# Optimization experiments

Hardware: AMD Instinct MI355X
Metric: run time of the kernel (lower is better)

The kernel has to match this reference:

```python
"""One inference step of a one-layer hybrid decoder with parallel GLA and RetNet branches.

Each layer (post-norm, DeepNorm residual scaling, adaLN conditioning):
  shift, scale, gate = split(c @ w_ada + b_ada)
  h = x * (1 + scale) + shift
  single combined input projection h @ w_in -> columns for
    GLA:    q, k (4 heads x 128), v, silu-gate z (4 heads x 256), low-rank forget input (16)
    RetNet: q, k (4 heads x 256), v, silu-gate z (4 heads x 512)
    merge gates: one D_MODEL-wide sigmoid gate per branch
  GLA branch: S_t = diag(alpha_t) S_{t-1} + k_t^T v_t, o_t = q_t S_t, alpha_t = sigmoid(lowrank(h))^(1/16),
              chunked exactly (per-token causal), per-head RMSNorm, times silu(z)
  RetNet branch: rotary (xPos-style rotation) on q, k; S_t = gamma_h S_{t-1} + k_t^T v_t, o_t = q_t S_t,
              chunkwise-recurrent form, per-head GroupNorm, times silu(z)
  each branch projected to D_MODEL, merged with its sigmoid gate, one output projection
  x <- LayerNorm(alpha * x + gate * out)

Inputs:
  x_prompt (BATCH, SEQ, D_MODEL), x_sample (DEC_BATCH, DEC_SEQ, D_MODEL)
  state_gla (DEPTH, DEC_BATCH, GLA_HEADS, GLA_DK, GLA_DV)  recurrent GLA state after PAST_LEN tokens
  state_ret (DEPTH, DEC_BATCH, RET_HEADS, RET_DK, RET_DV)  recurrent retention state after PAST_LEN tokens
  c_prompt (BATCH, D_MODEL), c_sample (DEC_BATCH, D_MODEL), then per-layer weights (leading DEPTH axis).
Outputs (tuple):
  y_prompt (BATCH, SEQ, D_MODEL)
  y_sample (DEC_BATCH, DEC_SEQ, D_MODEL)
  state_gla_prompt (DEPTH, BATCH, GLA_HEADS, GLA_DK, GLA_DV)
  state_ret_prompt (DEPTH, BATCH, RET_HEADS, RET_DK, RET_DV)
  state_gla_sample (DEPTH, DEC_BATCH, GLA_HEADS, GLA_DK, GLA_DV)
  state_ret_sample (DEPTH, DEC_BATCH, RET_HEADS, RET_DK, RET_DV)
"""
import math
import jax
import jax.numpy as jnp
from jax import lax
import numpy as np

D_MODEL = 1024
BATCH = 8
SEQ = 2048
DEPTH = 1
DEC_BATCH = 128
DEC_SEQ = 4
PAST_LEN = 16384

GLA_HEADS = 4
GLA_DK = D_MODEL // 8
GLA_DV = D_MODEL // 4
GLA_LOWRANK = 16
GLA_TAU = 16.0
GLA_CHUNK = 16
RET_HEADS = 4
RET_DK = D_MODEL // 4
RET_DV = D_MODEL // 2
RET_CHUNK = 128
ROPE_BASE = 10000.0

GK = GLA_HEADS * GLA_DK
GV = GLA_HEADS * GLA_DV
RK = RET_HEADS * RET_DK
RV = RET_HEADS * RET_DV
IN_SIZES = (GK, GK, GV, GV, GLA_LOWRANK, RK, RK, RV, RV, D_MODEL, D_MODEL)
D_IN = 2 * GK + 2 * GV + GLA_LOWRANK + 2 * RK + 2 * RV + 2 * D_MODEL

DEEPNORM_ALPHA = (2.0 * DEPTH) ** 0.25
DEEPNORM_BETA = (8.0 * DEPTH) ** -0.25
LN_EPS = 1e-5
HEAD_NORM_EPS = 1e-5


F32 = jnp.float32


def _split_in(p):
    cuts = [int(c) for c in np.cumsum(IN_SIZES)[:-1]]
    return jnp.split(p, cuts, axis=-1)


def _layernorm(x, g, b):
    x32 = x.astype(F32)
    mu = jnp.mean(x32, -1, keepdims=True)
    var = jnp.mean(jnp.square(x32 - mu), -1, keepdims=True)
    return ((x32 - mu) * lax.rsqrt(var + LN_EPS)).astype(x.dtype) * g + b


def _head_rmsnorm(o):
    B, T, H, DV = o.shape
    o = o * lax.rsqrt(jnp.mean(jnp.square(o), -1, keepdims=True) + HEAD_NORM_EPS)
    return o.reshape(B, T, H * DV)


def _head_groupnorm(o):
    B, T, H, DV = o.shape
    mu = jnp.mean(o, -1, keepdims=True)
    var = jnp.mean(jnp.square(o - mu), -1, keepdims=True)
    return ((o - mu) * lax.rsqrt(var + HEAD_NORM_EPS)).reshape(B, T, H * DV)


def _rotary(x, pos):
    half = x.shape[-1] // 2
    inv_freq = ROPE_BASE ** (-jnp.arange(half, dtype=F32) / half)
    ang = pos.astype(F32)[:, None] * inv_freq[None, :]
    cos = jnp.cos(ang)[None, :, None, :]
    sin = jnp.sin(ang)[None, :, None, :]
    x32 = x.astype(F32)
    x1, x2 = x32[..., :half], x32[..., half:]
    return jnp.concatenate([x1 * cos - x2 * sin, x1 * sin + x2 * cos], axis=-1)


def _to_chunks(a, L):
    B, T, H, d = a.shape
    return a.astype(F32).reshape(B, T // L, L, H, d).transpose(1, 0, 3, 2, 4)


def _from_chunks(o):
    N, B, H, L, d = o.shape
    return o.transpose(1, 0, 3, 2, 4).reshape(B, N * L, H, d)


def _gla(q, k, v, log_alpha, s0):
    """Gated linear attention, exact chunked form of the per-token recurrence.
    q, k, log_alpha: (B, T, H, dk); v: (B, T, H, dv); s0: (B, H, dk, dv)."""
    T = q.shape[1]
    L = math.gcd(T, GLA_CHUNK)
    causal = jnp.tril(jnp.ones((L, L), dtype=bool))

    def step(S, inp):
        qc, kc, vc, gc = inp
        b = jnp.cumsum(gc, axis=2)
        q_dec = qc * jnp.exp(b)
        k_dec = kc * jnp.exp(-b)
        A = jnp.where(causal, jnp.einsum('bhtd,bhsd->bhts', q_dec, k_dec), 0.0)
        o = jnp.einsum('bhtd,bhdv->bhtv', q_dec, S) + jnp.einsum('bhts,bhsv->bhtv', A, vc)
        b_last = b[:, :, -1:, :]
        S_new = jnp.exp(b_last[:, :, 0, :])[..., None] * S + jnp.einsum(
            'bhsd,bhsv->bhdv', kc * jnp.exp(b_last - b), vc)
        return S_new, o

    S, o = lax.scan(step, s0.astype(F32),
                    (_to_chunks(q, L), _to_chunks(k, L), _to_chunks(v, L), _to_chunks(log_alpha, L)))
    return _from_chunks(o), S


def _retention(q, k, v, s0):
    """Multi-scale retention, chunkwise-recurrent form.
    q, k: (B, T, H, dk); v: (B, T, H, dv); s0: (B, H, dk, dv)."""
    T, H = q.shape[1], q.shape[2]
    L = math.gcd(T, RET_CHUNK)
    log_gamma = jnp.log1p(-jnp.exp2(-5.0 - jnp.arange(H, dtype=F32)))
    idx = jnp.arange(L, dtype=F32)
    diff = idx[:, None] - idx[None, :]
    decay_intra = jnp.where(diff[None] >= 0, jnp.exp(jnp.maximum(diff, 0.0)[None] * log_gamma[:, None, None]), 0.0)
    decay_read = jnp.exp((idx + 1.0)[None, :] * log_gamma[:, None])
    decay_write = jnp.exp((L - 1.0 - idx)[None, :] * log_gamma[:, None])
    decay_chunk = jnp.exp(L * log_gamma)

    def step(S, inp):
        qc, kc, vc = inp
        A = jnp.einsum('bhtd,bhsd->bhts', qc, kc) * decay_intra
        o = jnp.einsum('bhts,bhsv->bhtv', A, vc) + jnp.einsum(
            'bhtd,bhdv->bhtv', qc, S) * decay_read[None, :, :, None]
        S_new = decay_chunk[None, :, None, None] * S + jnp.einsum(
            'bhsd,bhsv->bhdv', kc * decay_write[None, :, :, None], vc)
        return S_new, o

    S, o = lax.scan(step, s0.astype(F32), (_to_chunks(q, L), _to_chunks(k, L), _to_chunks(v, L)))
    return _from_chunks(o), S


def _layer(x, c, s_gla, s_ret, pos, w_ada, b_ada, w_in, w_lr2, b_lr2, gla_norm_g, ret_norm_g,
           w_branch_gla, w_branch_ret, w_out, ln_g, ln_b):
    B, T, _ = x.shape
    shift, scale, gate = jnp.split(c @ w_ada + b_ada, 3, axis=-1)
    h = x * (1.0 + scale[:, None, :]) + shift[:, None, :]
    qg, kg, vg, zg, lr, qr, kr, vr, zr, mg, mr = _split_in(h @ w_in)

    log_alpha = jax.nn.log_sigmoid((lr @ w_lr2 + b_lr2).astype(F32)) / GLA_TAU
    o_g, s_gla_new = _gla(qg.reshape(B, T, GLA_HEADS, GLA_DK) * (GLA_DK ** -0.5),
                          kg.reshape(B, T, GLA_HEADS, GLA_DK),
                          vg.reshape(B, T, GLA_HEADS, GLA_DV),
                          log_alpha.reshape(B, T, GLA_HEADS, GLA_DK), s_gla)
    o_g = _head_rmsnorm(o_g).astype(x.dtype) * gla_norm_g * jax.nn.silu(zg)

    o_r, s_ret_new = _retention(_rotary(qr.reshape(B, T, RET_HEADS, RET_DK), pos),
                                _rotary(kr.reshape(B, T, RET_HEADS, RET_DK), pos) * (RET_DK ** -0.5),
                                vr.reshape(B, T, RET_HEADS, RET_DV), s_ret)
    o_r = _head_groupnorm(o_r).astype(x.dtype) * ret_norm_g * jax.nn.silu(zr)

    merged = jax.nn.sigmoid(mg) * (o_g @ w_branch_gla) + jax.nn.sigmoid(mr) * (o_r @ w_branch_ret)
    y = _layernorm(DEEPNORM_ALPHA * x + gate[:, None, :] * (merged @ w_out), ln_g, ln_b)
    return y, s_gla_new.astype(s_gla.dtype), s_ret_new.astype(s_ret.dtype)


def setup_inputs(seed: int = 0) -> dict:
    key = jax.random.key(seed)
    ks = jax.random.split(key, 20)
    nrm = jax.random.normal
    col_scale = jnp.concatenate([
        jnp.full((s,), sc, dtype=F32) for s, sc in zip(
            IN_SIZES, (1.0, 1.0, DEEPNORM_BETA, 1.0, 1.0, 1.0, 1.0, DEEPNORM_BETA, 1.0, 1.0, 1.0))])
    return {
        'x_prompt': nrm(ks[0], (BATCH, SEQ, D_MODEL), F32),
        'x_sample': nrm(ks[1], (DEC_BATCH, DEC_SEQ, D_MODEL), F32),
        'state_gla': 0.1 * nrm(ks[2], (DEPTH, DEC_BATCH, GLA_HEADS, GLA_DK, GLA_DV), F32),
        'state_ret': 0.1 * nrm(ks[3], (DEPTH, DEC_BATCH, RET_HEADS, RET_DK, RET_DV), F32),
        'c_prompt': nrm(ks[4], (BATCH, D_MODEL), F32),
        'c_sample': nrm(ks[5], (DEC_BATCH, D_MODEL), F32),
        'w_ada': 0.5 * D_MODEL ** -0.5 * nrm(ks[6], (DEPTH, D_MODEL, 3 * D_MODEL), F32),
        'b_ada': 0.02 * nrm(ks[7], (DEPTH, 3 * D_MODEL), F32),
        'w_in': D_MODEL ** -0.5 * nrm(ks[8], (DEPTH, D_MODEL, D_IN), F32) * col_scale,
        'w_lr2': GLA_LOWRANK ** -0.5 * nrm(ks[9], (DEPTH, GLA_LOWRANK, GK), F32),
        'b_lr2': 0.1 * nrm(ks[10], (DEPTH, GK), F32),
        'gla_norm_g': 1.0 + 0.02 * nrm(ks[11], (DEPTH, GV), F32),
        'ret_norm_g': 1.0 + 0.02 * nrm(ks[12], (DEPTH, RV), F32),
        'w_branch_gla': DEEPNORM_BETA * GV ** -0.5 * nrm(ks[13], (DEPTH, GV, D_MODEL), F32),
        'w_branch_ret': DEEPNORM_BETA * RV ** -0.5 * nrm(ks[14], (DEPTH, RV, D_MODEL), F32),
        'w_out': DEEPNORM_BETA * D_MODEL ** -0.5 * nrm(ks[15], (DEPTH, D_MODEL, D_MODEL), F32),
        'ln_g': 1.0 + 0.02 * nrm(ks[16], (DEPTH, D_MODEL), F32),
        'ln_b': 0.02 * nrm(ks[17], (DEPTH, D_MODEL), F32),
    }


def reference(x_prompt, x_sample, state_gla, state_ret, c_prompt, c_sample, w_ada, b_ada, w_in,
              w_lr2, b_lr2, gla_norm_g, ret_norm_g, w_branch_gla, w_branch_ret, w_out, ln_g, ln_b):
    n_prompt, t_prompt = x_prompt.shape[0], x_prompt.shape[1]
    pos_prompt = jnp.arange(t_prompt, dtype=jnp.int32)
    pos_sample = PAST_LEN + jnp.arange(x_sample.shape[1], dtype=jnp.int32)
    y_p, y_s = x_prompt, x_sample
    gla_p, ret_p, gla_s, ret_s = [], [], [], []
    for l in range(DEPTH):
        weights = (w_ada[l], b_ada[l], w_in[l], w_lr2[l], b_lr2[l], gla_norm_g[l], ret_norm_g[l],
                   w_branch_gla[l], w_branch_ret[l], w_out[l], ln_g[l], ln_b[l])
        zero_gla = jnp.zeros((n_prompt, GLA_HEADS, GLA_DK, GLA_DV), x_prompt.dtype)
        zero_ret = jnp.zeros((n_prompt, RET_HEADS, RET_DK, RET_DV), x_prompt.dtype)
        y_p, sg_p, sr_p = _layer(y_p, c_prompt, zero_gla, zero_ret, pos_prompt, *weights)
        y_s, sg_s, sr_s = _layer(y_s, c_sample, state_gla[l], state_ret[l], pos_sample, *weights)
        gla_p.append(sg_p)
        ret_p.append(sr_p)
        gla_s.append(sg_s)
        ret_s.append(sr_s)
    return (y_p, y_s, jnp.stack(gla_p), jnp.stack(ret_p), jnp.stack(gla_s), jnp.stack(ret_s))
```

## Files before the change

### kernel.hip

```cpp
#include <hip/hip_runtime.h>
#include <cstdio>
#include <cstdint>
#include <cstring>

#define LAS __attribute__((address_space(3)))
#define DI __device__ __forceinline__
typedef unsigned short bf16_t;
typedef short bf16x8 __attribute__((ext_vector_type(8)));
typedef float f32x4 __attribute__((ext_vector_type(4)));
typedef unsigned u32x4 __attribute__((ext_vector_type(4)));
typedef unsigned u32x2 __attribute__((ext_vector_type(2)));

constexpr int DM = 1024;
constexpr int NTP = 16384, NTS = 512, NTOK = NTP + NTS, TP = 2048;
constexpr int NB_P = 8, NB_S = 128;
constexpr int PW = 11264;
constexpr int NIN = 11520;
constexpr int C_QG = 0, C_KG = 512, C_VG = 1024, C_ZG = 2048, C_QR = 3072, C_KR = 4096, C_VR = 5120, C_ZR = 7168, C_MG = 9216, C_MR = 10240;
constexpr int UW = 3072;
constexpr int CH = 64;
constexpr int NCHP = NTP / CH;
constexpr float LN_EPS = 1e-5f, HN_EPS = 1e-5f;
constexpr float DN_ALPHA = 1.189207115002721f;

// ... 394 lines not shown
    __syncthreads();
    {
        const float* wada = p.in[6]; const float* bada = p.in[7];
        float* ADA = (float*)(ws + WS_ADA);
        LAS float* cs = (LAS float*)lds;
        LAS float* red = (LAS float*)(lds + 65536);
        for (int task = bx; task < 9 * 48; task += G) {
            const int rg = task / 48, cb = task % 48, r0 = rg * 16, j0 = cb * 64;
            __syncthreads();
            for (int i = tid; i < 16 * 256; i += 512) { const int r = r0 + (i >> 8), k = (i & 255) * 4;
                f32x4 v = (f32x4){0.f, 0.f, 0.f, 0.f}; if (r < 136) v = r < NB_P ? *(const f32x4*)(p.in[4] + (size_t)r * 1024 + k) : *(const f32x4*)(p.in[5] + (size_t)(r - NB_P) * 1024 + k);
                *(LAS f32x4*)(cs + (i >> 8) * 1024 + k) = v; }
            __syncthreads();
            float a[16];
#pragma unroll
            for (int r = 0; r < 16; ++r) a[r] = 0.f;
            const int kbeg = wave * 128;
            for (int kb2 = kbeg; kb2 < kbeg + 128; kb2 += 32) {
                float wv[32];
#pragma unroll
                for (int q = 0; q < 32; ++q) wv[q] = wada[(size_t)(kb2 + q) * 3072 + j0 + lane];
#pragma unroll
                for (int q = 0; q < 32; q += 4) {
#pragma unroll
                    for (int r = 0; r < 16; ++r) { const f32x4 cv = *(const LAS f32x4*)(cs + r * 1024 + kb2 + q);
                        a[r] += cv[0] * wv[q] + cv[1] * wv[q + 1] + cv[2] * wv[q + 2] + cv[3] * wv[q + 3]; }
                    asm volatile("" ::: "memory");
                }
            }
#pragma unroll
            for (int r = 0; r < 16; ++r) red[(wave * 16 + r) * 64 + lane] = a[r];
            __syncthreads();
            for (int i = tid; i < 16 * 64; i += 512) { const int r = i >> 6, j = i & 63; float s = 0.f;
#pragma unroll
                for (int w = 0; w < 8; ++w) s += red[(w * 16 + r) * 64 + j];
                if (r0 + r < 136) ADA[(size_t)(r0 + r) * 3072 + j0 + j] = s + bada[j0 + j]; }
        }
        __syncthreads();
    }
}

DI void phase1(const Params& p) {
    const int tid = threadIdx.x, lane = tid & 63, wave = tid >> 6;
    const int gw = blockIdx.x * 8 + wave, NGW = gridDim.x * 8;
    const float* ADA = (const float*)(p.ws + WS_ADA); bf16_t* H = (bf16_t*)(p.ws + WS_H);
    for (int row = gw; row < NTOK; row += NGW) {
        const float* xr = row < NTP ? p.in[0] + (size_t)row * DM : p.in[1] + (size_t)(row - NTP) * DM;
        const int bidx = row < NTP ? (row >> 11) : (NB_P + ((row - NTP) >> 2));
        const float* ar = ADA + (size_t)bidx * 3072;
#pragma unroll
        for (int j = 0; j < 4; ++j) { const int c = 4 * lane + 256 * j;
            const f32x4 xv = *(const f32x4*)(xr + c), sh = *(const f32x4*)(ar + c), sc = *(const f32x4*)(ar + 1024 + c);
            const f32x4 hv = xv * (sc + 1.0f) + sh;
            u32x2 w; w.x = pk2(hv[0], hv[1]); w.y = pk2(hv[2], hv[3]);
            *(u32x2*)(H + (size_t)row * DM + c) = w; }
    }
}

DI void phase3(const Params& p, LAS unsigned char* lds) {
    const int tid = threadIdx.x;
    bf16_t* P = (bf16_t*)(p.ws + WS_P); const float* LR = (const float*)(p.ws + WS_LR); float* LAM = (float*)(p.ws + WS_LAM);
    const float* wl = p.in[9]; const float* bl = p.in[10];
    LAS float* lrs = (LAS float*)lds;
    LAS float* ebuf = (LAS float*)(lds + 4096);
    float w[16];
#pragma unroll
    for (int j = 0; j < 16; ++j) w[j] = wl[j * 512 + tid];
    const float bias = bl[tid];
    for (int item = blockIdx.x; item < NCHP + NB_S; item += gridDim.x) {
        const int tok0 = item < NCHP ? item * CH : NTP + (item - NCHP) * 4;
        const int nt = item < NCHP ? CH : 4;
        __syncthreads();
        for (int i = tid; i < nt * 16; i += 512) lrs[i] = LR[(size_t)tok0 * 16 + i];
        __syncthreads();
        float bc = 0.f;
        for (int t = 0; t < nt; ++t) {
            float x = bias;
#pragma unroll
            for (int j = 0; j < 16; j += 4) { const f32x4 l4 = *(const LAS f32x4*)(lrs + t * 16 + j); x += l4[0] * w[j] + l4[1] * w[j + 1] + l4[2] * w[j + 2] + l4[3] * w[j + 3]; }
            const float ls = fminf(x, 0.f) - log1pf(expf(-fabsf(x)));
            bc += ls * 0.0625f;
            ebuf[t * 512 + tid] = expf(bc);
        }
        LAM[(size_t)item * 512 + tid] = expf(bc);
        __syncthreads();
        for (int it = tid; it < nt * 64; it += 512) {
            const int t = it >> 6, c8 = (it & 63) * 8;
            bf16_t* pr = P + (size_t)(tok0 + t) * PW;
            const u32x4 qv = *(const u32x4*)(pr + C_QG + c8), kv = *(const u32x4*)(pr + C_KG + c8);
            const f32x4 e0 = *(const LAS f32x4*)(ebuf + t * 512 + c8), e1 = *(const LAS f32x4*)(ebuf + t * 512 + c8 + 4);
            const float ev[8] = {e0[0], e0[1], e0[2], e0[3], e1[0], e1[1], e1[2], e1[3]};
            const unsigned qw[4] = {qv.x, qv.y, qv.z, qv.w}, kw[4] = {kv.x, kv.y, kv.z, kv.w}; unsigned qo[4], ko[4];
#pragma unroll
            for (int j = 0; j < 4; ++j) {
                const float ea = ev[2 * j], eb = ev[2 * j + 1];
                qo[j] = pk2(bflo(qw[j]) * ea * 0.08838834764831845f, bfhi(qw[j]) * eb * 0.08838834764831845f);
                ko[j] = pk2(bflo(kw[j]) / ea, bfhi(kw[j]) / eb);
            }
            u32x4 o; o.x = qo[0]; o.y = qo[1]; o.z = qo[2]; o.w = qo[3]; *(u32x4*)(pr + C_QG + c8) = o;
            o.x = ko[0]; o.y = ko[1]; o.z = ko[2]; o.w = ko[3]; *(u32x4*)(pr + C_KG + c8) = o;
        }
    }
}

template <int RS> DI int imgaddr(int row, int col) {
    const int swz = RS == 128 ? ((row >> 1) & 7) : (row & 15);
    return row * RS + ((((col >> 3) ^ swz)) << 4) + ((col & 7) << 1);
}
template <int RS> DI bf16x8 frag(const LAS unsigned char* base, int rb, int ks, int lane) {
    return *(const LAS bf16x8*)(base + imgaddr<RS>(16 * rb + (lane & 15), 32 * ks + 8 * (lane >> 4)));
}
#define MFMA16(a, b, c) __builtin_amdgcn_mfma_f32_16x16x32_bf16((a), (b), (c), 0, 0, 0)

template <int DK, bool RET>
DI void prompt_task(const Params& p, LAS unsigned char* lds, int b, int h, int slice) {
    constexpr int RSQ = DK * 2;
    constexpr int OFF_Q = 0, OFF_K = 64 * RSQ, OFF_KT = 2 * 64 * RSQ, OFF_VT = OFF_KT + DK * 128, OFF_P = OFF_VT + 8192, OFF_S = OFF_P + 8192;
    constexpr int CPR = DK / 8;
    constexpr int NQ = 64 * CPR / 512;
    constexpr int NDB = DK / 128;
    constexpr int DV = RET ? 512 : 256;
    const int tid = threadIdx.x, lane = tid & 63, w = __builtin_amdgcn_readfirstlane(tid >> 6), r = lane & 15, g = lane >> 4;
    const bf16_t* P = (const bf16_t*)(p.ws + WS_P);
    bf16_t* O = (bf16_t*)(p.ws + WS_O); float* STAT = (float*)(p.ws + WS_STAT); const float* LAM = (const float*)(p.ws + WS_LAM);
    const int colQ = (RET ? C_QR : C_QG) + h * DK, colK = (RET ? C_KR : C_KG) + h * DK, colV = (RET ? C_VR : C_VG) + h * DV + slice * 64;
    const int ocol = (RET ? 1024 : 0) + h * DV + slice * 64;
    const int headidx = RET ? 4 + h : h;
    const float l2g = RET ? __log2f(1.0f - exp2f(-5.0f - (float)h)) : 0.f;
    const float gC = RET ? exp2f((float)CH * l2g) : 1.f;

    f32x4 accS[NDB][4];
#pragma unroll
    for (int j = 0; j < NDB; ++j)
#pragma unroll
        for (int v = 0; v < 4; ++v) accS[j][v] = (f32x4){0.f, 0.f, 0.f, 0.f};
    __syncthreads();
    for (int i = tid; i < 64 * RSQ / 16; i += 512) *(LAS u32x4*)(lds + OFF_S + i * 16) = (u32x4){0u, 0u, 0u, 0u};

    constexpr int NKI = 32 * CPR / 512;
    u32x4 rq[NQ], rk[NKI][2], rv[2];
    unsigned pfv = 0u, pfacc = 0u;
    const int vsp = tid & 31, vch = tid >> 5;
    rv[0] = (u32x4){0u, 0u, 0u, 0u}; rv[1] = rv[0];
    {
        const size_t tok0 = (size_t)b * TP;
#pragma unroll
        for (int i = 0; i < NQ; ++i) { const int id = tid + 512 * i, row = id / CPR, ch = id % CPR; rq[i] = *(const u32x4*)(P + (tok0 + row) * PW + colQ + ch * 8); }
#pragma unroll
        for (int j = 0; j < NKI; ++j) { const int id = tid + 512 * j, sp = id & 31, ch = id >> 5;
            rk[j][0] = *(const u32x4*)(P + (tok0 + 2 * sp) * PW + colK + ch * 8); rk[j][1] = *(const u32x4*)(P + (tok0 + 2 * sp + 1) * PW + colK + ch * 8); }
        if (tid < 256) { rv[0] = *(const u32x4*)(P + (tok0 + 2 * vsp) * PW + colV + vch * 8); rv[1] = *(const u32x4*)(P + (tok0 + 2 * vsp + 1) * PW + colV + vch * 8); }
    }
    for (int c = 0; c < TP / CH; ++c) {
        const size_t tok0 = (size_t)b * TP + (size_t)c * CH;
#pragma unroll
        for (int i = 0; i < NQ; ++i) { const int id = tid + 512 * i, row = id / CPR, ch = id % CPR; *(LAS u32x4*)(lds + OFF_Q + imgaddr<RSQ>(row, ch * 8)) = rq[i]; }
#pragma unroll
        for (int j = 0; j < NKI; ++j) { const int id = tid + 512 * j, sp = id & 31, ch = id >> 5;
            *(LAS u32x4*)(lds + OFF_K + imgaddr<RSQ>(2 * sp, ch * 8)) = rk[j][0];
            *(LAS u32x4*)(lds + OFF_K + imgaddr<RSQ>(2 * sp + 1, ch * 8)) = rk[j][1];
            const unsigned k0[4] = {rk[j][0].x, rk[j][0].y, rk[j][0].z, rk[j][0].w}, k1[4] = {rk[j][1].x, rk[j][1].y, rk[j][1].z, rk[j][1].w};
#pragma unroll
            for (int e = 0; e < 8; ++e) { const unsigned lo = (k0[e >> 1] >> ((e & 1) * 16)) & 0xffffu, hi = (k1[e >> 1] >> ((e & 1) * 16)) & 0xffffu;
                *(LAS unsigned*)(lds + OFF_KT + imgaddr<128>(ch * 8 + e, 2 * sp)) = lo | (hi << 16); }
        }
        if (tid < 256) { const unsigned v0[4] = {rv[0].x, rv[0].y, rv[0].z, rv[0].w}, v1[4] = {rv[1].x, rv[1].y, rv[1].z, rv[1].w};
#pragma unroll
            for (int e = 0; e < 8; ++e) { const unsigned lo = (v0[e >> 1] >> ((e & 1) * 16)) & 0xffffu, hi = (v1[e >> 1] >> ((e & 1) * 16)) & 0xffffu;
                *(LAS unsigned*)(lds + OFF_VT + imgaddr<128>(vch * 8 + e, 2 * vsp)) = lo | (hi << 16); } }
        __syncthreads();
        pfacc ^= pfv;
        if (c + 2 < TP / CH) {
            const size_t t2 = tok0 + 2 * CH;
            constexpr int NSL = RET ? 8 : 4, LPR = DK / 64  , NLN = 2 * 64 * LPR / NSL  ;
            if (tid < NLN) { const int line = tid * NSL + slice, which = line / (64 * LPR), row = (line % (64 * LPR)) / LPR, seg = line % LPR;
                pfv = *(const unsigned*)(P + (t2 + row) * PW + (which ? colK : colQ) + seg * 64); }
            else if (tid >= 256 && tid < 320) pfv = *(const unsigned*)(P + (t2 + (tid - 256)) * PW + colV);
        }
        if (c + 1 < TP / CH) {
            const size_t tn = tok0 + CH;
#pragma unroll
            for (int i = 0; i < NQ; ++i) { const int id = tid + 512 * i, row = id / CPR, ch = id % CPR; rq[i] = *(const u32x4*)(P + (tn + row) * PW + colQ + ch * 8); }
#pragma unroll
            for (int j = 0; j < NKI; ++j) { const int id = tid + 512 * j, sp = id & 31, ch = id >> 5;
                rk[j][0] = *(const u32x4*)(P + (tn + 2 * sp) * PW + colK + ch * 8); rk[j][1] = *(const u32x4*)(P + (tn + 2 * sp + 1) * PW + colK + ch * 8); }
            if (tid < 256) { rv[0] = *(const u32x4*)(P + (tn + 2 * vsp) * PW + colV + vch * 8); rv[1] = *(const u32x4*)(P + (tn + 2 * vsp + 1) * PW + colV + vch * 8); }
        }
        {
            const int tb = w & 3, sh = w >> 2;
            f32x4 a1[2]; a1[0] = (f32x4){0.f, 0.f, 0.f, 0.f}; a1[1] = a1[0];
            if (!(sh == 1 && tb < 2)) {
#pragma unroll 4
                for (int ks = 0; ks < DK / 32; ++ks) {
                    const bf16x8 qB = frag<RSQ>(lds + OFF_Q, tb, ks, lane);
                    const bf16x8 k0 = frag<RSQ>(lds + OFF_K, 2 * sh, ks, lane), k1 = frag<RSQ>(lds + OFF_K, 2 * sh + 1, ks, lane);
                    a1[0] = MFMA16(k0, qB, a1[0]); a1[1] = MFMA16(k1, qB, a1[1]);
                }
            }
#pragma unroll
            for (int i = 0; i < 2; ++i) { const int t = 16 * tb + r, s0 = 16 * (2 * sh + i) + 4 * g;
                const float e0 = (s0 + 0 <= t) ? a1[i][0] : 0.f, e1 = (s0 + 1 <= t) ? a1[i][1] : 0.f, e2 = (s0 + 2 <= t) ? a1[i][2] : 0.f, e3 = (s0 + 3 <= t) ? a1[i][3] : 0.f;
                u32x2 pw; pw.x = pk2(e0, e1); pw.y = pk2(e2, e3);
                *(LAS u32x2*)(lds + OFF_P + imgaddr<128>(t, s0)) = pw; }
        }
        __syncthreads();
        {
            const int tb = w & 3, vb0 = 2 * (w >> 2);
            f32x4 a2[2]; a2[0] = (f32x4){0.f, 0.f, 0.f, 0.f}; a2[1] = a2[0];
#pragma unroll
            for (int ks = 0; ks < 2; ++ks) {
                const bf16x8 pB = frag<128>(lds + OFF_P, tb, ks, lane);
#pragma unroll
                for (int i = 0; i < 2; ++i) { const bf16x8 vA = frag<128>(lds + OFF_VT, vb0 + i, ks, lane); a2[i] = MFMA16(vA, pB, a2[i]); }
            }
#pragma unroll 4
            for (int ks = 0; ks < DK / 32; ++ks) {
                const bf16x8 qB = frag<RSQ>(lds + OFF_Q, tb, ks, lane);
#pragma unroll
                for (int i = 0; i < 2; ++i) { const bf16x8 sA = frag<RSQ>(lds + OFF_S, vb0 + i, ks, lane); a2[i] = MFMA16(sA, qB, a2[i]); }
            }
            const int tl = 16 * tb + r; const size_t token = tok0 + tl;
            const float sc = RET ? exp2f((float)(tl + 1) * l2g) : 1.f;
            float s1 = 0.f, s2 = 0.f;
#pragma unroll
            for (int i = 0; i < 2; ++i) { a2[i] = a2[i] * sc;
                s1 += (a2[i][0] + a2[i][1]) + (a2[i][2] + a2[i][3]);
                s2 += (a2[i][0] * a2[i][0] + a2[i][1] * a2[i][1]) + (a2[i][2] * a2[i][2] + a2[i][3] * a2[i][3]);
                u32x2 ow; ow.x = pk2(a2[i][0], a2[i][1]); ow.y = pk2(a2[i][2], a2[i][3]);
                *(u32x2*)(O + token * UW + ocol + 16 * (vb0 + i) + 4 * g) = ow; }
            s1 += __shfl_xor(s1, 16); s1 += __shfl_xor(s1, 32); s2 += __shfl_xor(s2, 16); s2 += __shfl_xor(s2, 32);
            if (g == 0) { float* so = STAT + ((token * 8 + headidx) * 16 + slice * 2 + (w >> 2)) * 2; so[0] = s1; so[1] = s2; }
        }
        {
#pragma unroll
            for (int ks = 0; ks < 2; ++ks) {
                bf16x8 vB[4];
#pragma unroll
                for (int v = 0; v < 4; ++v) vB[v] = frag<128>(lds + OFF_VT, v, ks, lane);
#pragma unroll
                for (int j = 0; j < NDB; ++j) { const bf16x8 kA = frag<128>(lds + OFF_KT, w * NDB + j, ks, lane);
#pragma unroll
                    for (int v = 0; v < 4; ++v) accS[j][v] = MFMA16(kA, vB[v], accS[j][v]); }
            }
#pragma unroll
            for (int j = 0; j < NDB; ++j) {
                f32x4 lam;
                if (RET) lam = (f32x4){gC, gC, gC, gC};
                else lam = *(const f32x4*)(LAM + (size_t)(b * (TP / CH) + c) * 512 + h * 128 + 16 * (w * NDB + j) + 4 * g);
#pragma unroll
                for (int v = 0; v < 4; ++v) accS[j][v] = accS[j][v] * lam;
            }
        }
        __syncthreads();
#pragma unroll
        for (int j = 0; j < NDB; ++j)
#pragma unroll
            for (int v = 0; v < 4; ++v) { u32x2 sw; sw.x = pk2(accS[j][v][0], accS[j][v][1]); sw.y = pk2(accS[j][v][2], accS[j][v][3]);
                *(LAS u32x2*)(lds + OFF_S + imgaddr<RSQ>(16 * v + r, 16 * (w * NDB + j) + 4 * g)) = sw; }
    }
    pfacc ^= pfv;
    if (pfacc == 0x9e3779b9u) ((unsigned*)(p.ws + WS_CTL))[8] = pfacc;
    float* So = p.out + (RET ? OUT_SRP : OUT_SGP) + ((size_t)(b * 4 + h) * DK) * DV + slice * 64;
#pragma unroll
    for (int j = 0; j < NDB; ++j)
#pragma unroll
        for (int v = 0; v < 4; ++v)
#pragma unroll
            for (int e = 0; e < 4; ++e) So[(size_t)(16 * (w * NDB + j) + 4 * g + e) * DV + 16 * v + r] = accS[j][v][e];
}

template <int DK, bool RET>
DI void sample_task(const Params& p, LAS unsigned char* lds, int b, int h) {
    constexpr int DV = RET ? 512 : 256;
    constexpr int NCG = DV / 4;
    constexpr int NRG = 512 / NCG;
    constexpr int RPT = DK / NRG;
    const int tid = threadIdx.x, lane = tid & 63, w = tid >> 6;
    const bf16_t* P = (const bf16_t*)(p.ws + WS_P); bf16_t* U = (bf16_t*)(p.ws + WS_U); const float* LAM = (const float*)(p.ws + WS_LAM);
    const int colQ = (RET ? C_QR : C_QG) + h * DK, colK = (RET ? C_KR : C_KG) + h * DK, colV = (RET ? C_VR : C_VG) + h * DV, colZ = (RET ? C_ZR : C_ZG) + h * DV;
    const int ucol = (RET ? 1024 : 0) + h * DV;
    const size_t tok0 = (size_t)NTP + (size_t)b * 4;
    const float l2g = RET ? __log2f(1.0f - exp2f(-5.0f - (float)h)) : 0.f;
    LAS float* qs = (LAS float*)lds;
    LAS float* ks = qs + 4 * DK;
    LAS float* lam = ks + 4 * DK;
    LAS float* am = lam + DK;
    LAS float* st = am + 16;
    LAS float* red = (LAS float*)(lds + 16384);
    __syncthreads();
    for (int i = tid; i < 4 * DK; i += 512) { const int t = i / DK, d = i % DK;
        qs[i] = bf1(P[(tok0 + t) * PW + colQ + d]); ks[i] = bf1(P[(tok0 + t) * PW + colK + d]); }
    for (int i = tid; i < DK; i += 512) lam[i] = RET ? exp2f(4.0f * l2g) : LAM[(size_t)(NCHP + b) * 512 + h * 128 + i];
    __syncthreads();
    for (int pr = w; pr < 16; pr += 8) { const int t = pr >> 2, s = pr & 3; float a = 0.f;
        for (int d = lane; d < DK; d += 64) a += qs[t * DK + d] * ks[s * DK + d];
        a = wave_sum(a); if (lane == 0) am[pr] = (s <= t) ? a : 0.f; }
    const int cg = tid % NCG, rg = tid / NCG;
    f32x4 vv[4], oo[4];
#pragma unroll
    for (int t = 0; t < 4; ++t) { const u32x2 x = *(const u32x2*)(P + (tok0 + t) * PW + colV + 4 * cg);
        vv[t] = (f32x4){bflo(x.x), bfhi(x.x), bflo(x.y), bfhi(x.y)}; oo[t] = (f32x4){0.f, 0.f, 0.f, 0.f}; }
    const float* S0 = p.in[RET ? 3 : 2] + ((size_t)(b * 4 + h) * DK) * DV + 4 * cg;
    float* S1 = p.out + (RET ? OUT_SRS : OUT_SGS) + ((size_t)(b * 4 + h) * DK) * DV + 4 * cg;
#pragma unroll 8
    for (int i = 0; i < RPT; ++i) {
        const int d = rg + NRG * i;
        const f32x4 s0 = *(const f32x4*)(S0 + (size_t)d * DV);
        f32x4 n = s0;
#pragma unroll
        for (int t = 0; t < 4; ++t) { n += vv[t] * ks[t * DK + d]; oo[t] += s0 * qs[t * DK + d]; }
        *(f32x4*)(S1 + (size_t)d * DV) = n * lam[d];
    }
#pragma unroll
    for (int t = 0; t < 4; ++t) *(LAS f32x4*)(red + ((rg * 4 + t) * DV + 4 * cg)) = oo[t];
    __syncthreads();
    const int ft = tid / NCG, fcg = tid % NCG; const bool fin = tid < 4 * NCG;
    f32x4 o = (f32x4){0.f, 0.f, 0.f, 0.f};
    if (fin) {
#pragma unroll
        for (int q = 0; q < NRG; ++q) o += *(const LAS f32x4*)(red + ((q * 4 + ft) * DV + 4 * fcg));
#pragma unroll
        for (int s = 0; s < 4; ++s) o += vv[s] * am[ft * 4 + s];
        if (RET) o = o * exp2f((float)(ft + 1) * l2g);
        float s1 = (o[0] + o[1]) + (o[2] + o[3]), s2 = (o[0] * o[0] + o[1] * o[1]) + (o[2] * o[2] + o[3] * o[3]);
        s1 = wave_sum(s1); s2 = wave_sum(s2);
        if (lane == 0) { st[w * 2] = s1; st[w * 2 + 1] = s2; }
    }
    __syncthreads();
    if (fin) {
        constexpr int WPT = NCG / 64;
        float s1 = 0.f, s2 = 0.f;
#pragma unroll
        for (int q = 0; q < WPT; ++q) { s1 += st[(ft * WPT + q) * 2]; s2 += st[(ft * WPT + q) * 2 + 1]; }
        float mu = 0.f, rstd;
        if (RET) { mu = s1 * (1.0f / DV); rstd = rsqrtf(fmaxf(s2 * (1.0f / DV) - mu * mu, 0.f) + HN_EPS); }
        else rstd = rsqrtf(s2 * (1.0f / DV) + HN_EPS);
        const float* gn = p.in[RET ? 12 : 11] + h * DV + 4 * fcg;
        const f32x4 gv = *(const f32x4*)gn;
        const u32x2 zx = *(const u32x2*)(P + (tok0 + ft) * PW + colZ + 4 * fcg);
        const f32x4 z = (f32x4){bflo(zx.x), bfhi(zx.x), bflo(zx.y), bfhi(zx.y)};
        f32x4 u;
#pragma unroll
        for (int e = 0; e < 4; ++e) u[e] = (o[e] - mu) * rstd * gv[e] * siluf_(z[e]);
        u32x2 uw; uw.x = pk2(u[0], u[1]); uw.y = pk2(u[2], u[3]);
        *(u32x2*)(U + (tok0 + ft) * UW + ucol + 4 * fcg) = uw;
    }
}

#ifndef SQUOTA
#define SQUOTA 6
#endif
DI void phase4(const Params& p, LAS unsigned char* lds) {
    const int bx = blockIdx.x;
    volatile LAS unsigned* MISC = (volatile LAS unsigned*)(lds + LDS_MISC);
#ifndef REP4
#define REP4 0
#endif
    unsigned* qctr = (unsigned*)(p.ws + WS_CTL) + 64;
#define SAMPLE_PULL(quota) do { for (int _n = 0; _n < (quota); ++_n) { \
        __syncthreads(); \
        if (threadIdx.x == 0) MISC[4] = __hip_atomic_fetch_add(qctr, 1u, __ATOMIC_RELAXED, __HIP_MEMORY_SCOPE_AGENT); \
        __syncthreads(); \
        const int _t = (int)MISC[4]; \
        if (_t >= 1024) break; \
        if (_t < 512) sample_task<256, true>(p, lds, _t >> 2, _t & 3); \
        else sample_task<128, false>(p, lds, (_t - 512) >> 2, _t & 3); } } while (0)
    if (gridDim.x == 256) {
        const int xcd = bx & 7, i = bx >> 3;
        const int grp = xcd * 4 + (i >> 3);
        const int gt = (xcd & 3) * 32 + i;
        if (xcd < 4) {
            prompt_task<256, true>(p, lds, grp >> 2, grp & 3, i & 7);
            prompt_task<128, false>(p, lds, gt >> 4, (gt >> 2) & 3, gt & 3);
            SAMPLE_PULL(1024);
        } else {
            SAMPLE_PULL(SQUOTA);
            prompt_task<256, true>(p, lds, grp >> 2, grp & 3, i & 7);
            SAMPLE_PULL(1024);
        }
    } else {
        for (int t = bx; t < 256; t += gridDim.x) prompt_task<256, true>(p, lds, t >> 5, (t >> 3) & 3, t & 7);
        for (int t = bx; t < 128; t += gridDim.x) prompt_task<128, false>(p, lds, t >> 4, (t >> 2) & 3, t & 3);
        SAMPLE_PULL(1024);
    }
}

template <int K, int KB  >
DI void tail_mma(const bf16_t* __restrict__ Arow, const bf16_t* __restrict__ Wrow, f32x4& acc) {
    for (int k0 = 0; k0 < K; k0 += 32 * KB) {
        bf16x8 a[KB], w[KB];
#pragma unroll
        for (int j = 0; j < KB; ++j) { a[j] = *(const bf16x8*)(Arow + k0 + 32 * j); w[j] = *(const bf16x8*)(Wrow + k0 + 32 * j); }
#pragma unroll
        for (int j = 0; j < KB; ++j) acc = MFMA16(w[j], a[j], acc);
    }
}
DI void tail_branch(const Params& p) {
    const int lane = threadIdx.x & 63, r = lane & 15, g = lane >> 4;
    const int gw = blockIdx.x * 8 + (threadIdx.x >> 6), NGW = gridDim.x * 8;
    const bf16_t* U = (const bf16_t*)(p.ws + WS_U); const bf16_t* W = (const bf16_t*)(p.ws + WS_WBR); const bf16_t* P = (const bf16_t*)(p.ws + WS_P); bf16_t* MRG = (bf16_t*)(p.ws + WS_MRG);
    for (int tile = gw; tile < 32 * 64; tile += NGW) {
        const int t0 = NTP + (tile >> 6) * 16, n0 = (tile & 63) * 16;
        const bf16_t* Ar = U + (size_t)(t0 + r) * UW + 8 * g; const bf16_t* Wr = W + (size_t)(n0 + r) * UW + 8 * g;
        f32x4 acc = (f32x4){0.f, 0.f, 0.f, 0.f};
        tail_mma<1024, 8>(Ar, Wr, acc);
        const u32x2 gq = *(const u32x2*)(P + (size_t)(t0 + r) * PW + C_MG + n0 + 4 * g), rq = *(const u32x2*)(P + (size_t)(t0 + r) * PW + C_MR + n0 + 4 * g);
        const float mg[4] = {bflo(gq.x), bfhi(gq.x), bflo(gq.y), bfhi(gq.y)};
        float mr[4] = {bflo(rq.x), bfhi(rq.x), bflo(rq.y), bfhi(rq.y)};
#pragma unroll
        for (int e = 0; e < 4; ++e) { mr[e] = fmaxf(mr[e], -60.f); acc[e] *= (1.0f + __expf(-mr[e])) / (1.0f + __expf(-mg[e])); }
        tail_mma<2048, 8>(Ar + 1024, Wr + 1024, acc);
        u32x2 o; o.x = pk2(acc[0] * sigmoidf_(mr[0]), acc[1] * sigmoidf_(mr[1])); o.y = pk2(acc[2] * sigmoidf_(mr[2]), acc[3] * sigmoidf_(mr[3]));
        *(u32x2*)(MRG + (size_t)(t0 + r) * DM + n0 + 4 * g) = o;
    }
}
DI void tail_out(const Params& p) {
    const int lane = threadIdx.x & 63, r = lane & 15, g = lane >> 4;
    const int gw = blockIdx.x * 8 + (threadIdx.x >> 6), NGW = gridDim.x * 8;
    const bf16_t* A = (const bf16_t*)(p.ws + WS_MRG); const bf16_t* W = (const bf16_t*)(p.ws + WS_WO); const float* ADA = (const float*)(p.ws + WS_ADA);
    float* Y = p.out + OUT_Y;
    for (int tile = gw; tile < 32 * 64; tile += NGW) {
        const int t0 = NTP + (tile >> 6) * 16, n0 = (tile & 63) * 16;
        const int row = t0 + r;
        const bf16_t* Ar = A + (size_t)row * DM + 8 * g; const bf16_t* Wr = W + (size_t)(n0 + r) * DM + 8 * g;
        f32x4 acc = (f32x4){0.f, 0.f, 0.f, 0.f};
        tail_mma<1024, 8>(Ar, Wr, acc);
        const int c = n0 + 4 * g;
        const f32x4 xv = *(const f32x4*)(p.in[1] + (size_t)(row - NTP) * DM + c);
        const f32x4 gv = *(const f32x4*)(ADA + (size_t)(NB_P + ((row - NTP) >> 2)) * 3072 + 2048 + c);
        *(f32x4*)(Y + (size_t)row * DM + c) = xv * DN_ALPHA + gv * acc;
    }
}

DI void phase5(const Params& p) {
    const int tid = threadIdx.x, lane = tid & 63, wave = tid >> 6;
    const int gw = blockIdx.x * 8 + wave, NGW = gridDim.x * 8;
    const bf16_t* P = (const bf16_t*)(p.ws + WS_P); const bf16_t* O = (const bf16_t*)(p.ws + WS_O); bf16_t* U = (bf16_t*)(p.ws + WS_U);
    const float* STAT = (const float*)(p.ws + WS_STAT);
    for (int row = gw; row < NTP; row += NGW) {
        u32x4 ovv[6], zvv[6];
#pragma unroll
        for (int j = 0; j < 6; ++j) { const int c = 8 * lane + 512 * j;
            ovv[j] = *(const u32x4*)(O + (size_t)row * UW + c);
            zvv[j] = *(const u32x4*)(P + (size_t)row * PW + (c < 1024 ? C_ZG + c : C_ZR + (c - 1024))); }
        float mu, rstd;
        {
            const f32x4 sv = *(const f32x4*)(STAT + (size_t)row * 256 + lane * 4);
            float s1 = sv[0] + sv[2], s2 = sv[1] + sv[3];
            if (lane < 32 && (lane & 7) >= 4) { s1 = 0.f; s2 = 0.f; }
            s1 += __shfl_xor(s1, 1); s2 += __shfl_xor(s2, 1); s1 += __shfl_xor(s1, 2); s2 += __shfl_xor(s2, 2); s1 += __shfl_xor(s1, 4); s2 += __shfl_xor(s2, 4);
            if (lane < 32) { mu = 0.f; rstd = rsqrtf(s2 * (1.0f / 256.f) + HN_EPS); }
            else { mu = s1 * (1.0f / 512.f); rstd = rsqrtf(fmaxf(s2 * (1.0f / 512.f) - mu * mu, 0.f) + HN_EPS); }
        }
#pragma unroll
        for (int j = 0; j < 6; ++j) {
            const int c = 8 * lane + 512 * j;
            const int hd = c < 1024 ? (c >> 8) : 4 + ((c - 1024) >> 9);
            const float m = __shfl(mu, hd * 8), rs = __shfl(rstd, hd * 8);
            const u32x4 ov = ovv[j], zv = zvv[j];
            const float* gp = c < 1024 ? p.in[11] + c : p.in[12] + (c - 1024);
            const f32x4 g0 = *(const f32x4*)gp, g1 = *(const f32x4*)(gp + 4);
            const unsigned ow[4] = {ov.x, ov.y, ov.z, ov.w}, zw[4] = {zv.x, zv.y, zv.z, zv.w}; unsigned uw[4];
#pragma unroll
            for (int q = 0; q < 4; ++q) {
                const float ga = q < 2 ? g0[2 * q] : g1[2 * q - 4], gb = q < 2 ? g0[2 * q + 1] : g1[2 * q - 3];
                const float a = (bflo(ow[q]) - m) * rs * ga * siluf_(bflo(zw[q])), bb = (bfhi(ow[q]) - m) * rs * gb * siluf_(bfhi(zw[q]));
                uw[q] = pk2(a, bb);
            }
            u32x4 o; o.x = uw[0]; o.y = uw[1]; o.z = uw[2]; o.w = uw[3];
            *(u32x4*)(U + (size_t)row * UW + c) = o;
        }
    }
}

DI void phase8(const Params& p) {
    const int tid = threadIdx.x, lane = tid & 63, wave = tid >> 6;
    const int gw = blockIdx.x * 8 + wave, NGW = gridDim.x * 8;
    float* Y = p.out + OUT_Y; const float* YST = (const float*)(p.ws + WS_YST);
    const float* lg = p.in[16]; const float* lb = p.in[17];
    f32x4 gv[4], bv[4];
#pragma unroll
    for (int j = 0; j < 4; ++j) { const int c = 4 * lane + 256 * j; gv[j] = *(const f32x4*)(lg + c); bv[j] = *(const f32x4*)(lb + c); }
    for (int row = gw; row < NTOK; row += NGW) {
        f32x4 v[4];
#pragma unroll
        for (int j = 0; j < 4; ++j) v[j] = *(const f32x4*)(Y + (size_t)row * DM + 4 * lane + 256 * j);
        float s1 = 0.f;
#pragma unroll
        for (int j = 0; j < 4; ++j) s1 += (v[j][0] + v[j][1]) + (v[j][2] + v[j][3]);
        const float mean = wave_sum(s1) * (1.0f / DM); float s2 = 0.f;
#pragma unroll
        for (int j = 0; j < 4; ++j) { v[j] = v[j] - mean; s2 += (v[j][0] * v[j][0] + v[j][1] * v[j][1]) + (v[j][2] * v[j][2] + v[j][3] * v[j][3]); }
        const float rstd = rsqrtf(wave_sum(s2) * (1.0f / DM) + LN_EPS);
#pragma unroll
        for (int j = 0; j < 4; ++j) *(f32x4*)(Y + (size_t)row * DM + 4 * lane + 256 * j) = v[j] * rstd * gv[j] + bv[j];
    }
}

constexpr int NPHASE = 9;
__global__ void __launch_bounds__(512, 2) fwd_kernel(Params p) {
    extern __shared__ __attribute__((aligned(16))) unsigned char lds_raw[];
    LAS unsigned char* lds = (LAS unsigned char*)lds_raw;
    volatile LAS unsigned* MISC = (volatile LAS unsigned*)(lds + LDS_MISC);
    const int tid = threadIdx.x;
    for (int u = tid; u < (LDS_BYTES - LDS_MISC) / 4; u += 512) ((LAS unsigned*)(lds + LDS_MISC))[u] = 0u;
    __syncthreads();
    const int lo = p.ph_lo, hi = p.ph_hi;
    XcdBarrier bar; bar.bar = (unsigned*)(p.ws + WS_CTL) + CW_BAR; bar.x = 0; bar.st = nullptr;
    if (hi - lo > 1) bar = xcd_barrier_post((unsigned*)(p.ws + WS_CTL) + CW_BAR, MISC + 8);
#ifndef PHMASK
#define PHMASK 0x1ff
#endif
#define IN(k) (((PHMASK >> (k)) & 1) && lo <= (k) && (k) < hi)
#define SEAM(k) do { if (IN(k) && IN((k) + 1)) xcd_barrier(bar); } while (0)
    unsigned char* ws = p.ws;
#ifndef REPMASK
#define REPMASK 0
#endif
#define REP(k) ((REPMASK >> (k)) & 1)
#define P2BODY do { pg8::Gemm g{(const bf16_t*)(ws + WS_H), (const bf16_t*)(ws + WS_WIN), NTOK, NIN, DM}; \
        pg8::StaticOrder S; S.init(NTOK, NIN, gridDim.x, blockIdx.x); \
        EpiIn E{(bf16_t*)(ws + WS_P), (float*)(ws + WS_LR), (const float*)(ws + WS_COS), (const float*)(ws + WS_SIN)}; \
        pg8::gemm_phase<EpiIn, pg8::StaticOrder>(lds, g, S, E); } while (0)
#define P6BODY do { tail_branch(p); pg8::Gemm g{(const bf16_t*)(ws + WS_U), (const bf16_t*)(ws + WS_WBR), NTP, DM, UW}; \
        pg8::StaticOrder S; S.init(NTP, DM, gridDim.x, blockIdx.x); \
        EpiBranch E{(const bf16_t*)(ws + WS_P), (bf16_t*)(ws + WS_MRG)}; \
        pg8::gemm_phase<EpiBranch, pg8::StaticOrder>(lds, g, S, E); } while (0)
#define P7BODY do { tail_out(p); pg8::Gemm g{(const bf16_t*)(ws + WS_MRG), (const bf16_t*)(ws + WS_WO), NTP, DM, DM}; \
        pg8::StaticOrder S; S.init(NTP, DM, gridDim.x, blockIdx.x); \
        EpiOut E{p.in[0], p.in[1], (const float*)(ws + WS_ADA), p.out + OUT_Y, (float*)(ws + WS_YST)}; \
        pg8::gemm_phase<EpiOut, pg8::StaticOrder>(lds, g, S, E); } while (0)
    if (IN(0)) { phase0(p, lds); if (REP(0)) { xcd_barrier(bar); phase0(p, lds); } } SEAM(0);
    if (IN(1)) { phase1(p); if (REP(1)) { xcd_barrier(bar); phase1(p); } } SEAM(1);
    if (IN(2)) { P2BODY; if (REP(2)) { xcd_barrier(bar); P2BODY; } } SEAM(2);
    if (IN(3)) { phase3(p, lds); if (REP(3)) { xcd_barrier(bar); P2BODY; xcd_barrier(bar); phase3(p, lds); } } SEAM(3);
    if (IN(4)) { phase4(p, lds); if (REP(4)) { xcd_barrier(bar); phase4(p, lds); } } SEAM(4);
    if (IN(5)) { phase5(p); if (REP(5)) { xcd_barrier(bar); phase5(p); } } SEAM(5);
    if (IN(6)) { P6BODY; if (REP(6)) { xcd_barrier(bar); P6BODY; } } SEAM(6);
    if (IN(7)) { P7BODY; if (REP(7)) { xcd_barrier(bar); P7BODY; } } SEAM(7);
    if (IN(8)) { phase8(p); if (REP(8)) { xcd_barrier(bar); P7BODY; xcd_barrier(bar); phase8(p); } }
}

#ifndef N_LAUNCH_SPLIT
#define N_LAUNCH_SPLIT 0
#endif

extern "C" void kernel_launch(void* const* d_in, const int* in_sizes, int n_in, void* d_out, int out_size, void* d_ws, size_t ws_size, hipStream_t stream) {
    static int ready = 0;
    if (!ready) {
        if (n_in != 18 || ws_size < WS_END) { fprintf(stderr, "kernel_launch: unexpected n_in %d or ws_size %zu (need %zu)\n", n_in, ws_size, (size_t)WS_END); }
        if (hipFuncSetAttribute((const void*)fwd_kernel, hipFuncAttributeMaxDynamicSharedMemorySize, LDS_BYTES) != hipSuccess) fprintf(stderr, "kernel_launch: hipFuncSetAttribute failed\n");
        ready = 1;
    }
    Params p; memset(&p, 0, sizeof(p));
    for (int i = 0; i < 18; ++i) p.in[i] = (const float*)d_in[i];
    p.out = (float*)d_out; p.ws = (unsigned char*)d_ws;
    (void)hipMemsetAsync((char*)d_ws + WS_CTL, 0, 1 * MiB, stream);
#if N_LAUNCH_SPLIT
    for (int k = 0; k < NPHASE; ++k) { p.ph_lo = k; p.ph_hi = k + 1; hipLaunchKernelGGL(fwd_kernel, dim3(256), dim3(512), LDS_BYTES, stream, p); }
#else
    p.ph_lo = 0; p.ph_hi = NPHASE; hipLaunchKernelGGL(fwd_kernel, dim3(256), dim3(512), LDS_BYTES, stream, p);
#endif
    hipError_t e = hipGetLastError();
    if (e != hipSuccess) fprintf(stderr, "kernel_launch: launch failed: %s\n", hipGetErrorString(e));
}
```

Measured before the change: 1.314 ms.

## Batch nontemporal state loads in sample task and simplify phase4 task scheduling

The per-token state update in the decode sample task now loads 16 state rows at once with nontemporal loads, then computes and writes them back with nontemporal stores. This raises memory-level parallelism and keeps the large streamed state out of cache. The phase4 schedule is also reworked. The XCD-dependent interleaving, where half the blocks pulled sample tasks before their prompt task, is replaced by a uniform order: every block runs its prompt tasks, with 128-wide tasks limited to the first 16 blocks per XCD, then pulls sample tasks from the atomic queue. Holding 16 f32x4 values per thread raises register pressure, and the new schedule can leave the XCDs less balanced.

```diff
diff --git a/kernel.hip b/kernel.hip
--- a/kernel.hip
+++ b/kernel.hip
@@ -720,14 +720,19 @@
         vv[t] = (f32x4){bflo(x.x), bfhi(x.x), bflo(x.y), bfhi(x.y)}; oo[t] = (f32x4){0.f, 0.f, 0.f, 0.f}; }
     const float* S0 = p.in[RET ? 3 : 2] + ((size_t)(b * 4 + h) * DK) * DV + 4 * cg;
     float* S1 = p.out + (RET ? OUT_SRS : OUT_SGS) + ((size_t)(b * 4 + h) * DK) * DV + 4 * cg;
-#pragma unroll 8
-    for (int i = 0; i < RPT; ++i) {
-        const int d = rg + NRG * i;
-        const f32x4 s0 = *(const f32x4*)(S0 + (size_t)d * DV);
-        f32x4 n = s0;
-#pragma unroll
-        for (int t = 0; t < 4; ++t) { n += vv[t] * ks[t * DK + d]; oo[t] += s0 * qs[t * DK + d]; }
-        *(f32x4*)(S1 + (size_t)d * DV) = n * lam[d];
+    constexpr int SB = 16;
+    for (int i0 = 0; i0 < RPT; i0 += SB) {
+        f32x4 sv[SB];
+#pragma unroll
+        for (int q = 0; q < SB; ++q) sv[q] = __builtin_nontemporal_load((const f32x4*)(S0 + (size_t)(rg + NRG * (i0 + q)) * DV));
+#pragma unroll
+        for (int q = 0; q < SB; ++q) {
+            const int d = rg + NRG * (i0 + q);
+            f32x4 n = sv[q];
+#pragma unroll
+            for (int t = 0; t < 4; ++t) { n += vv[t] * ks[t * DK + d]; oo[t] += sv[q] * qs[t * DK + d]; }
+            __builtin_nontemporal_store(n * lam[d], (f32x4*)(S1 + (size_t)d * DV));
+        }
     }
 #pragma unroll
     for (int t = 0; t < 4; ++t) *(LAS f32x4*)(red + ((rg * 4 + t) * DV + 4 * cg)) = oo[t];
@@ -765,43 +770,34 @@
     }
 }
 
-#ifndef SQUOTA
-#define SQUOTA 6
-#endif
 DI void phase4(const Params& p, LAS unsigned char* lds) {
     const int bx = blockIdx.x;
     volatile LAS unsigned* MISC = (volatile LAS unsigned*)(lds + LDS_MISC);
 #ifndef REP4
 #define REP4 0
 #endif
-    unsigned* qctr = (unsigned*)(p.ws + WS_CTL) + 64;
-#define SAMPLE_PULL(quota) do { for (int _n = 0; _n < (quota); ++_n) { \
-        __syncthreads(); \
-        if (threadIdx.x == 0) MISC[4] = __hip_atomic_fetch_add(qctr, 1u, __ATOMIC_RELAXED, __HIP_MEMORY_SCOPE_AGENT); \
-        __syncthreads(); \
-        const int _t = (int)MISC[4]; \
-        if (_t >= 1024) break; \
-        if (_t < 512) sample_task<256, true>(p, lds, _t >> 2, _t & 3); \
-        else sample_task<128, false>(p, lds, (_t - 512) >> 2, _t & 3); } } while (0)
     if (gridDim.x == 256) {
         const int xcd = bx & 7, i = bx >> 3;
-        const int grp = xcd * 4 + (i >> 3);
-        const int gt = (xcd & 3) * 32 + i;
-        if (xcd < 4) {
-            prompt_task<256, true>(p, lds, grp >> 2, grp & 3, i & 7);
-            prompt_task<128, false>(p, lds, gt >> 4, (gt >> 2) & 3, gt & 3);
-            SAMPLE_PULL(1024);
-        } else {
-            SAMPLE_PULL(SQUOTA);
-            prompt_task<256, true>(p, lds, grp >> 2, grp & 3, i & 7);
-            SAMPLE_PULL(1024);
-        }
+        for (int rep = 0; rep < 1 + (REP4 & 1); ++rep)
+        { const int grp = xcd * 4 + (i >> 3); prompt_task<256, true>(p, lds, grp >> 2, grp & 3, i & 7); }
+        for (int rep = 0; rep < 1 + ((REP4 >> 1) & 1); ++rep)
+        if (i < 16) { const int grp = xcd * 4 + (i >> 2); prompt_task<128, false>(p, lds, grp >> 2, grp & 3, i & 3); }
     } else {
         for (int t = bx; t < 256; t += gridDim.x) prompt_task<256, true>(p, lds, t >> 5, (t >> 3) & 3, t & 7);
         for (int t = bx; t < 128; t += gridDim.x) prompt_task<128, false>(p, lds, t >> 4, (t >> 2) & 3, t & 3);
-        SAMPLE_PULL(1024);
-    }
-}
+    }
+    unsigned* qctr = (unsigned*)(p.ws + WS_CTL) + 64;
+    for (;;) {
+        __syncthreads();
+        if (threadIdx.x == 0) MISC[4] = __hip_atomic_fetch_add(qctr, 1u, __ATOMIC_RELAXED, __HIP_MEMORY_SCOPE_AGENT);
+        __syncthreads();
+        const int t = (int)MISC[4];
+        if (t >= 1024) break;
+        if (t < 512) sample_task<256, true>(p, lds, t >> 2, t & 3);
+        else sample_task<128, false>(p, lds, (t - 512) >> 2, t & 3);
+    }
+}
+
 
 template <int K, int KB  >
 DI void tail_mma(const bf16_t* __restrict__ Arow, const bf16_t* __restrict__ Wrow, f32x4& acc) {
```

New measurement: 1.196 ms. 1.1x faster.
